# Performance work log

Measured on AMD Instinct MI355X. Metric: run time of the kernel, lower is better.

## Reference

```python
"""One layer of a chunk-causal hybrid streaming-encoder trunk (Hymba-style parallel head groups).

Inputs:
  x          (BATCH, SEQ, D_MODEL)  residual stream
  p          (DEPTH, BATCH, SEQ, PLE_DIM)  per-layer input embeddings
  positions  (BATCH, SEQ) int32     absolute frame positions (streaming offset + index)
  layer parameters stacked along a leading DEPTH axis
Output:
  (BATCH, SEQ, D_MODEL)

Per layer:
  h = RMSNorm_pre(x)
  [sb_q|sb_k|sb_v|sb_gate|c_q|c_kv|k_rope|mla_gate] = h @ W_in      (one combined input projection)
  group A: stick-breaking attention (strictly causal, no positions)  -> head RMSNorm -> * silu(sb_gate)
  group B: multi-head latent attention, low-rank q / kv, decoupled rotary key,
           block-causal chunk mask                                  -> head RMSNorm -> * silu(mla_gate)
  y = concat(A, B) @ W_out                                          (one output projection)
  x = x + RMSNorm_post(y)                                           (sandwich norm)
  x = x + RMSNorm(p[i] @ W_ple) * sigmoid(x @ W_pg + b_pg)          (per-layer input embedding)
"""
import jax, jax.numpy as jnp
from jax import lax
import numpy as np

D_MODEL = 1024
BATCH = 8
SEQ = 4096
DEPTH = 1

CHUNK = 64
Q_BLOCK = 128

HEAD_DIM = 64
N_SB_HEADS = 8
D_SB = N_SB_HEADS * HEAD_DIM
N_MLA_HEADS = 8
QK_NOPE_DIM = 64
QK_ROPE_DIM = 32
V_HEAD_DIM = 64
Q_LORA_RANK = 256
KV_LORA_RANK = 128
D_MLA = N_MLA_HEADS * V_HEAD_DIM
D_MIX = D_SB + D_MLA
ROPE_THETA = 10000.0
PLE_DIM = 256
EPS = 1e-6

IN_SPLITS = (D_SB, D_SB, D_SB, D_SB, Q_LORA_RANK, KV_LORA_RANK, QK_ROPE_DIM, D_MLA)
D_IN = sum(IN_SPLITS)
IN_SPLIT_IDX = tuple(int(v) for v in np.cumsum(IN_SPLITS)[:-1])


def rms_norm(x, g):
    xf = x.astype(jnp.float32)
    y = xf * lax.rsqrt(jnp.mean(xf * xf, axis=-1, keepdims=True) + EPS)
    return (y * g.astype(jnp.float32)).astype(x.dtype)


def head_rms_norm(o, g):
    B, S, H, d = o.shape
    return rms_norm(o, g.reshape(H, d)).reshape(B, S, H * d)


def to_blocks(a):
    B, S = a.shape[:2]
    return a.reshape(B, S // Q_BLOCK, Q_BLOCK, *a.shape[2:]).swapaxes(0, 1)


def from_blocks(a):
    a = a.swapaxes(0, 1)
    return a.reshape(a.shape[0], a.shape[1] * a.shape[2], *a.shape[3:])


def apply_rope(x, positions):
    half = x.shape[-1] // 2
    freq = ROPE_THETA ** (-jnp.arange(half, dtype=jnp.float32) / half)
    ang = positions.astype(jnp.float32)[..., None] * freq
    ang = ang.reshape(ang.shape[:2] + (1,) * (x.ndim - 3) + (half,))
    cos, sin = jnp.cos(ang).astype(x.dtype), jnp.sin(ang).astype(x.dtype)
    x1, x2 = x[..., :half], x[..., half:]
    return jnp.concatenate([x1 * cos - x2 * sin, x2 * cos + x1 * sin], axis=-1)


def stick_breaking_attention(q, k, v):
    S = k.shape[1]
    scale = HEAD_DIM ** -0.5
    key_idx = jnp.arange(S)

    def block(args):
        b_idx, q_blk = args
        z = jnp.einsum('bqhd,bkhd->bhqk', q_blk, k).astype(jnp.float32) * scale
        t_idx = b_idx * Q_BLOCK + jnp.arange(Q_BLOCK)
        past = key_idx[None, :] < t_idx[:, None]
        log_fail = jnp.where(past, jax.nn.log_sigmoid(-z), 0.0)
        suffix = lax.cumsum(log_fail, axis=3, reverse=True) - log_fail
        w = jnp.where(past, jnp.exp(jax.nn.log_sigmoid(z) + suffix), 0.0)
        return jnp.einsum('bhqk,bkhd->bqhd', w.astype(v.dtype), v)

    out = lax.map(block, (jnp.arange(S // Q_BLOCK), to_blocks(q)))
    return from_blocks(out)


def latent_attention(q_nope, q_rope, k_nope, k_rope, v):
    S = k_nope.shape[1]
    scale = (QK_NOPE_DIM + QK_ROPE_DIM) ** -0.5
    key_chunk = jnp.arange(S) // CHUNK

    def block(args):
        b_idx, qn, qr = args
        z = (jnp.einsum('bqhd,bkhd->bhqk', qn, k_nope)
             + jnp.einsum('bqhr,bkr->bhqk', qr, k_rope)).astype(jnp.float32) * scale
        q_chunk = (b_idx * Q_BLOCK + jnp.arange(Q_BLOCK)) // CHUNK
        visible = key_chunk[None, :] <= q_chunk[:, None]
        z = jnp.where(visible, z, -jnp.inf)
        w = jax.nn.softmax(z, axis=-1)
        return jnp.einsum('bhqk,bkhd->bqhd', w.astype(v.dtype), v)

    out = lax.map(block, (jnp.arange(S // Q_BLOCK), to_blocks(q_nope), to_blocks(q_rope)))
    return from_blocks(out)


def setup_inputs(seed: int = 0) -> dict:
    key = jax.random.key(seed)
    ks = jax.random.split(key, 20)

    def w(k, shape, fan_in):
        return jax.random.normal(k, shape, jnp.float32) * fan_in ** -0.5

    def gain(k, n):
        return 1.0 + 0.05 * jax.random.normal(k, (DEPTH, n), jnp.float32)

    x = jax.random.normal(ks[0], (BATCH, SEQ, D_MODEL), jnp.float32)
    p = jax.random.normal(ks[1], (DEPTH, BATCH, SEQ, PLE_DIM), jnp.float32)
    start = jax.random.randint(ks[2], (BATCH, 1), 0, 4096, dtype=jnp.int32)
    positions = start + jnp.arange(SEQ, dtype=jnp.int32)[None, :]
    return {
        'x': x,
        'p': p,
        'positions': positions,
        'norm_pre_g': gain(ks[3], D_MODEL),
        'w_in': w(ks[4], (DEPTH, D_MODEL, D_IN), D_MODEL),
        'q_norm_g': gain(ks[5], Q_LORA_RANK),
        'w_uq': w(ks[6], (DEPTH, Q_LORA_RANK, N_MLA_HEADS * (QK_NOPE_DIM + QK_ROPE_DIM)), Q_LORA_RANK),
        'kv_norm_g': gain(ks[7], KV_LORA_RANK),
        'w_ukv': w(ks[8], (DEPTH, KV_LORA_RANK, N_MLA_HEADS * (QK_NOPE_DIM + V_HEAD_DIM)), KV_LORA_RANK),
        'sb_out_norm_g': gain(ks[9], D_SB),
        'mla_out_norm_g': gain(ks[10], D_MLA),
        'w_out': w(ks[11], (DEPTH, D_MIX, D_MODEL), D_MIX),
        'norm_post_g': gain(ks[12], D_MODEL),
        'w_ple': w(ks[13], (DEPTH, PLE_DIM, D_MODEL), PLE_DIM),
        'ple_norm_g': gain(ks[14], D_MODEL),
        'w_ple_gate': w(ks[15], (DEPTH, D_MODEL, D_MODEL), D_MODEL),
        'b_ple_gate': 0.02 * jax.random.normal(ks[16], (DEPTH, D_MODEL), jnp.float32),
    }


def reference(x, p, positions, norm_pre_g, w_in, q_norm_g, w_uq, kv_norm_g, w_ukv,
              sb_out_norm_g, mla_out_norm_g, w_out, norm_post_g, w_ple, ple_norm_g,
              w_ple_gate, b_ple_gate):
    B, S, _ = x.shape
    for i in range(DEPTH):
        h = rms_norm(x, norm_pre_g[i])
        proj = h @ w_in[i]
        sb_q, sb_k, sb_v, sb_g, c_q, c_kv, k_rope, mla_g = jnp.split(proj, IN_SPLIT_IDX, axis=-1)

        sb_o = stick_breaking_attention(sb_q.reshape(B, S, N_SB_HEADS, HEAD_DIM),
                                        sb_k.reshape(B, S, N_SB_HEADS, HEAD_DIM),
                                        sb_v.reshape(B, S, N_SB_HEADS, HEAD_DIM))
        sb_y = head_rms_norm(sb_o, sb_out_norm_g[i]) * jax.nn.silu(sb_g)

        q = (rms_norm(c_q, q_norm_g[i]) @ w_uq[i]).reshape(B, S, N_MLA_HEADS, QK_NOPE_DIM + QK_ROPE_DIM)
        q_nope, q_rope = q[..., :QK_NOPE_DIM], apply_rope(q[..., QK_NOPE_DIM:], positions)
        kv = (rms_norm(c_kv, kv_norm_g[i]) @ w_ukv[i]).reshape(B, S, N_MLA_HEADS, QK_NOPE_DIM + V_HEAD_DIM)
        k_nope, v = kv[..., :QK_NOPE_DIM], kv[..., QK_NOPE_DIM:]
        k_rope = apply_rope(k_rope, positions)
        mla_o = latent_attention(q_nope, q_rope, k_nope, k_rope, v)
        mla_y = head_rms_norm(mla_o, mla_out_norm_g[i]) * jax.nn.silu(mla_g)

        y = jnp.concatenate([sb_y, mla_y], axis=-1) @ w_out[i]
        x = x + rms_norm(y, norm_post_g[i])

        ple = rms_norm(p[i] @ w_ple[i], ple_norm_g[i])
        x = x + ple * jax.nn.sigmoid(x @ w_ple_gate[i] + b_ple_gate[i])
    return x
```

## Files before the change

### kernel.hip

```cpp
#include <hip/hip_runtime.h>
#include <cstdio>
#include <cstdint>
#include <cmath>
namespace pg8 {
#define PG8_LAS __attribute__((address_space(3)))
typedef unsigned short bf16_t;
typedef short bf16x8 __attribute__((ext_vector_type(8)));
typedef float f32x4 __attribute__((ext_vector_type(4)));
typedef unsigned u32x4 __attribute__((ext_vector_type(4)));
constexpr int BM = 256, BK = 64, HALF = 128, HTB = HALF * BK * 2  , STAGE_BYTES = 8 * HTB, NXCD = 8, WGM = 8;

__host__ __device__ __forceinline__ int lds_byte(int r, int c) { const int st = (r >> 4) * 2 + (c >> 5), rr = r & 15, cc = c & 31, ob = rr * 64 + cc * 2; return st * 1024 + (ob ^ (((ob >> 9) & 1) << 5)); }
__host__ __device__ __forceinline__ void stage_rc(int b, int& R, int& C) { const int st = b / 1024, sb = b % 1024, swz = sb ^ (((sb >> 9) & 1) << 5); R = (st >> 1) * 16 + swz / 64; C = (st & 1) * 32 + (swz % 64) / 2; }
__host__ __device__ __forceinline__ int perm32(int rho) { const int n = rho >> 4, i = rho & 15; return 8 * (i >> 2) + 4 * n + (i & 3); }

struct Unit { int pm, pn; };
struct Gemm { const bf16_t* A; const bf16_t* Bt; int M, N, K; };

struct StaticOrder {
    int nM, nN, nwg, G, c;
    __host__ __device__ void init(int M, int N, int G_, int c_) { nM = M / BM; nN = N / BM; nwg = nM * nN; G = G_; c = c_; }
    __host__ __device__ bool next(int i, Unit& u) const {
        const long L = (long)i * G + c; if (L >= nwg) return false;
        int wgid = (int)L; { const int q = nwg / NXCD, r = nwg % NXCD, xcd = wgid % NXCD, off = wgid / NXCD; wgid = (xcd < r ? xcd * (q + 1) : r * (q + 1) + (xcd - r) * q) + off; }
// ... 290 lines not shown
#undef PG8_MMA
#undef PG8_WAIT_V
#undef PG8_WAIT_L
#undef PG8_BAR
#undef PG8_SCHED
}
}
namespace att {
using bf16x8 = __attribute__((ext_vector_type(8))) short;
using s16x4 = __attribute__((ext_vector_type(4))) short;
using f32x16 = __attribute__((ext_vector_type(16))) float;
using f32x4 = __attribute__((ext_vector_type(4))) float;
using u32x4 = __attribute__((ext_vector_type(4))) unsigned;
typedef unsigned short bf16_t;
#define ALAS __attribute__((address_space(3)))
constexpr int SEQ = 4096, KSLOT = 16384, VSLOT = 8192, NSLOT = 3;
constexpr int L_K = 0, L_V = NSLOT * KSLOT, L_WS = L_V + NSLOT * VSLOT, L_FLAG = L_WS + 8 * 64 * 4, L_OST = L_FLAG + 256, L_END = L_OST + 8 * 8192;
constexpr float kEps = 1e-6f;
constexpr float SB_DONE = 151.0f;
__device__ __forceinline__ int crow(int r, int hi) { return (r & 3) + 8 * (r >> 2) + 4 * hi; }
__device__ __forceinline__ void glds16(const void* gsrc, unsigned lds_dst) { unsigned keep;
    asm volatile("s_mov_b32 %0, m0\n\ts_mov_b32 m0, %2\n\ts_nop 0\n\tglobal_load_lds_dwordx4 %1, off\n\ts_mov_b32 m0, %0" : "=&s"(keep) : "v"(gsrc), "s"(lds_dst) : "memory"); }
typedef float f32x2_t __attribute__((ext_vector_type(2))); typedef __bf16 bf16x2_t __attribute__((ext_vector_type(2)));
__device__ __forceinline__ unsigned cvtpk(float lo, float hi) { f32x2_t v = {lo, hi}; bf16x2_t b = __builtin_convertvector(v, bf16x2_t); return __builtin_bit_cast(unsigned, b); }
#define A_WAIT_BAR(N) asm volatile("s_waitcnt vmcnt(" #N ") lgkmcnt(0)\n\ts_barrier" ::: "memory")

template <int ND0> __device__ __forceinline__ void qkt(f32x16& p0, f32x16& p1, const ALAS char* Kslot, const bf16x8* qr, int r32, int hi) {
    const ALAS char* kb = Kslot + hi * 1024 + r32 * 16;
    p0 = f32x16{}; p1 = f32x16{};
#pragma unroll
    for (int d0 = 0; d0 < ND0; ++d0) {
        const bf16x8 b0 = *(const ALAS bf16x8*)(kb + d0 * 2048);
        const bf16x8 b1 = *(const ALAS bf16x8*)(kb + d0 * 2048 + 512);
        p0 = __builtin_amdgcn_mfma_f32_32x32x16_bf16(b0, qr[d0], p0, 0, 0, 0);
        p1 = __builtin_amdgcn_mfma_f32_32x32x16_bf16(b1, qr[d0], p1, 0, 0, 0);
    }
}
__device__ __forceinline__ void pv(f32x16* o, int vb, bf16x8 pa0, bf16x8 pa1, bf16x8 pa2, bf16x8 pa3) {
#pragma unroll
    for (int d0 = 0; d0 < 2; ++d0) { s16x4 lo[4], hi[4];
#pragma unroll
        for (int ks = 0; ks < 4; ++ks) {
            asm volatile("ds_read_b64_tr_b16 %0,%1 offset:%c2" : "=&v"(lo[ks]) : "v"(vb), "i"(d0 * 4096 + ks * 1024) : "memory");
            asm volatile("ds_read_b64_tr_b16 %0,%1 offset:%c2" : "=&v"(hi[ks]) : "v"(vb), "i"(d0 * 4096 + ks * 1024 + 512) : "memory"); }
        asm volatile("s_waitcnt lgkmcnt(0)" ::: "memory"); __builtin_amdgcn_sched_barrier(0);
#define A_PK(k) (bf16x8){lo[k][0], lo[k][1], lo[k][2], lo[k][3], hi[k][0], hi[k][1], hi[k][2], hi[k][3]}
        o[d0] = __builtin_amdgcn_mfma_f32_32x32x16_bf16(pa0, A_PK(0), o[d0], 0, 0, 0);
        o[d0] = __builtin_amdgcn_mfma_f32_32x32x16_bf16(pa1, A_PK(1), o[d0], 0, 0, 0);
        o[d0] = __builtin_amdgcn_mfma_f32_32x32x16_bf16(pa2, A_PK(2), o[d0], 0, 0, 0);
        o[d0] = __builtin_amdgcn_mfma_f32_32x32x16_bf16(pa3, A_PK(3), o[d0], 0, 0, 0);
#undef A_PK
    }
}
__device__ __forceinline__ float xhalf_sum(float v) { auto rr = __builtin_amdgcn_permlane32_swap(__float_as_uint(v), __float_as_uint(v), false, false); return __uint_as_float(rr[0]) + __uint_as_float(rr[1]); }
__device__ __forceinline__ float xhalf_max(float v) { auto rr = __builtin_amdgcn_permlane32_swap(__float_as_uint(v), __float_as_uint(v), false, false); return fmaxf(__uint_as_float(rr[0]), __uint_as_float(rr[1])); }

template <bool SBK> __device__ __forceinline__ void attn_unit(int b, int h, int qb, const bf16_t* Q, const bf16_t* K, const bf16_t* V, const bf16_t* gate, const float* gnorm, bf16_t* out, int goff, ALAS char* shm) {
    constexpr int DQK = SBK ? 64 : 96, QP = SBK ? 512 : 768, ND0 = DQK / 16;
    const int tid = threadIdx.x, lane = tid & 63, r32 = lane & 31, hi = lane >> 5; const int wid = __builtin_amdgcn_readfirstlane(tid >> 6);
    const long rowbase = (long)b * SEQ; const int q0 = qb * 256;
    const bf16_t* Qw = Q + (rowbase + q0 + wid * 32) * QP + h * DQK;
    const bf16_t* Kh = K + rowbase * QP + h * DQK; const bf16_t* Vh = V + rowbase * 512 + h * 64;
    const unsigned lds0 = (unsigned)(uintptr_t)shm;
    ALAS float* wsf = (ALAS float*)(shm + L_WS) + wid * 64;
    ALAS unsigned* flags = (ALAS unsigned*)(shm + L_FLAG);
    const bf16_t* ksrc = Kh + (long)lane * QP + wid * 8;
    const bf16_t* ksrc2 = Kh + (long)lane * QP + (8 + (wid & 3)) * 8;
    const bf16_t* vsrc = Vh + (long)(16 * (wid & 3) + (lane >> 2)) * 512 + (wid >> 2) * 32 + (lane & 3) * 8;
    const unsigned kdst = lds0 + L_K + wid * 1024, vdst = lds0 + L_V + wid * 1024;
    const int NT = 4 * qb + 4;
    const int tw = 4 * qb + (wid >> 1);
#define A_TILE(i) (SBK ? (NT - 1 - (i)) : (i))
#define A_DMA(i, s) do { const int t_ = A_TILE(i); glds16(ksrc + (long)t_ * 64 * QP, (unsigned)__builtin_amdgcn_readfirstlane(kdst + (s) * KSLOT)); \
        if (!SBK) glds16(ksrc2 + (long)t_ * 64 * QP, (unsigned)__builtin_amdgcn_readfirstlane(kdst + 8192 + (s) * KSLOT)); \
        glds16(vsrc + (long)t_ * 64 * 512, (unsigned)__builtin_amdgcn_readfirstlane(vdst + (s) * VSLOT)); } while (0)
    A_DMA(0, 0); A_DMA(1, 1);
    bf16x8 qr[ND0];
#pragma unroll
    for (int d0 = 0; d0 < ND0; ++d0) qr[d0] = *(const bf16x8*)(Qw + (long)r32 * QP + d0 * 16 + hi * 8);
    f32x16 o[2]; o[0] = f32x16{}; o[1] = f32x16{};
    float m_run = -INFINITY, l_run = 0.f, carry = 0.f;
    const int vb0 = (int)(lds0 + L_V) + ((lane >> 4) & 1) * 32 + (lane & 3) * 8 + (4 * hi + ((lane & 15) >> 2)) * 64;
    int slot = 0;
    for (int i = 0; i < NT; ++i) {
        if (i + 1 < NT) { if (SBK) { A_WAIT_BAR(2); } else { A_WAIT_BAR(3); } } else { A_WAIT_BAR(0); }
        if (SBK && i > 0) {
            const ALAS unsigned* fl = flags + ((i - 1) & 1) * 8; unsigned all = 1u;
#pragma unroll
            for (int w = 0; w < 8; ++w) all &= fl[w];
            if (all) break;
        }
        if (i + 2 < NT) { const int s2 = (slot >= 1) ? slot - 1 : slot + 2; A_DMA(i + 2, s2); }
        const int t = A_TILE(i);
        if (t <= tw) {
            f32x16 p0, p1;
            qkt<ND0>(p0, p1, shm + L_K + slot * KSLOT, qr, r32, hi);
            if (SBK) {
                if (t == tw) { const int qrel = 32 * (wid & 1) + r32;
#pragma unroll
                    for (int r = 0; r < 16; ++r) { const int kv = crow(r, hi); if (kv >= qrel) p0[r] = -INFINITY; if (kv + 32 >= qrel) p1[r] = -INFINITY; } }
                f32x16 s0, s1;
#pragma unroll
                for (int r = 0; r < 16; ++r) {
                    s0[r] = fmaxf(p0[r], 0.f) + __builtin_amdgcn_logf(1.0f + __builtin_amdgcn_exp2f(-fabsf(p0[r])));
                    s1[r] = fmaxf(p1[r], 0.f) + __builtin_amdgcn_logf(1.0f + __builtin_amdgcn_exp2f(-fabsf(p1[r])));
                }
// ... 62 lines not shown
    const long grow0 = rowbase + q0 + wid * 32;
#pragma unroll
    for (int i = 0; i < 4; ++i) {
        const int row = i * 8 + (lane >> 3), ch = lane & 7;
        const f32x4 a = *(const ALAS f32x4*)(stg + row * 64 + ch * 8), c = *(const ALAS f32x4*)(stg + row * 64 + ch * 8 + 4);
        float ss = ((a[0] * a[0] + a[1] * a[1]) + (a[2] * a[2] + a[3] * a[3])) + ((c[0] * c[0] + c[1] * c[1]) + (c[2] * c[2] + c[3] * c[3]));
        ss += __shfl_xor(ss, 1); ss += __shfl_xor(ss, 2); ss += __shfl_xor(ss, 4);
        const float rn = 1.0f / sqrtf(ss * (1.0f / 64.0f) + kEps);
        const size_t off = (size_t)(grow0 + row) * 1024 + goff + h * 64 + ch * 8;
        const u32x4 gv = *(const u32x4*)(gate + off);
        const f32x4 g0 = *(const f32x4*)(gnorm + h * 64 + ch * 8), g1 = *(const f32x4*)(gnorm + h * 64 + ch * 8 + 4);
        float v[8];
#pragma unroll
        for (int e = 0; e < 4; ++e) { v[e] = a[e] * rn * g0[e]; v[4 + e] = c[e] * rn * g1[e]; }
        u32x4 w;
#pragma unroll
        for (int e = 0; e < 4; ++e) { const unsigned gw = gv[e]; w[e] = cvtpk(v[2 * e] * __uint_as_float(gw << 16), v[2 * e + 1] * __uint_as_float(gw & 0xffff0000u)); }
        *(u32x4*)(out + off) = w;
    }
    A_WAIT_BAR(0);
#undef A_TILE
#undef A_DMA
}

constexpr int M_K = 0, M_V = NSLOT * KSLOT, M_WS = M_V + 4 * VSLOT, M_END = M_WS + 8 * 64 * 4;
constexpr float MLA_THR = 8.0f;
#define A_BAR_L() asm volatile("s_waitcnt lgkmcnt(0)\n\ts_barrier" ::: "memory")
__device__ __forceinline__ void mla_unit(int b, int h, int qb, const bf16_t* Q, const bf16_t* K, const bf16_t* V, const bf16_t* gate, const float* gnorm, bf16_t* out, int goff, ALAS char* shm) {
    constexpr int QP = 768, ND0 = 6;
    const int tid = threadIdx.x, lane = tid & 63, r32 = lane & 31, hi = lane >> 5; const int wid = __builtin_amdgcn_readfirstlane(tid >> 6);
    const int grp = wid >> 2;
    const long rowbase = (long)b * SEQ; const int q0 = qb * 256;
    const bf16_t* Qw = Q + (rowbase + q0 + wid * 32) * QP + h * 96;
    const bf16_t* Kh = K + rowbase * QP + h * 96; const bf16_t* Vh = V + rowbase * 512 + h * 64;
    const unsigned lds0 = (unsigned)(uintptr_t)shm;
    ALAS float* wsf = (ALAS float*)(shm + M_WS) + wid * 64;
    const bf16_t* ksrc = Kh + (long)lane * QP + wid * 8;
    const bf16_t* ksrc2 = Kh + (long)lane * QP + (8 + (wid & 3)) * 8;
    const bf16_t* vsrc = Vh + (long)(16 * (wid & 3) + (lane >> 2)) * 512 + (wid >> 2) * 32 + (lane & 3) * 8;
    const unsigned kdst = lds0 + M_K + wid * 1024, vdst = lds0 + M_V + wid * 1024;
    const int NT = 4 * qb + 4, tw = 4 * qb + (wid >> 1);
#define M_DMA(t_) do { const int tt_ = (t_); const int ks_ = tt_ % 3, vs_ = tt_ & 3; glds16(ksrc + (long)tt_ * 64 * QP, (unsigned)__builtin_amdgcn_readfirstlane(kdst + ks_ * KSLOT)); \
        glds16(ksrc2 + (long)tt_ * 64 * QP, (unsigned)__builtin_amdgcn_readfirstlane(kdst + 8192 + ks_ * KSLOT)); \
        glds16(vsrc + (long)tt_ * 64 * 512, (unsigned)__builtin_amdgcn_readfirstlane(vdst + vs_ * VSLOT)); } while (0)
    M_DMA(0); M_DMA(1);
    bf16x8 qr[ND0];
#pragma unroll
    for (int d0 = 0; d0 < ND0; ++d0) qr[d0] = *(const bf16x8*)(Qw + (long)r32 * QP + d0 * 16 + hi * 8);
    f32x16 o[2]; o[0] = f32x16{}; o[1] = f32x16{};
    f32x16 negm = f32x16{}; f32x16 p0 = f32x16{}, p1 = f32x16{};
    u32x4 pw0 = {0u, 0u, 0u, 0u}, pw1 = pw0, pw2 = pw0, pw3 = pw0;
    float m_hat = 0.f, l_run = 0.f; bool need = false;
    const int vb0 = (int)(lds0 + M_V) + ((lane >> 4) & 1) * 32 + (lane & 3) * 8 + (4 * hi + ((lane & 15) >> 2)) * 64;
#define M_BAR_EVEN(t_) do { if ((t_) + 1 < NT) { A_WAIT_BAR(3); } else { A_WAIT_BAR(0); } if ((t_) + 2 < NT) M_DMA((t_) + 2); } while (0)
#define M_STAGE_A(t_, PVON, QKON) do { const int ta_ = (t_); \
        if (PVON) { \
            if (need) { _Pragma("unroll") for (int r = 0; r < 16; ++r) { const float f = wsf[crow(r, hi)]; o[0][r] *= f; o[1][r] *= f; } } \
            pv(o, vb0 + ((ta_ - 1) & 3) * VSLOT, __builtin_bit_cast(bf16x8, pw0), __builtin_bit_cast(bf16x8, pw1), __builtin_bit_cast(bf16x8, pw2), __builtin_bit_cast(bf16x8, pw3)); } \
        if (QKON) { const ALAS char* kb = shm + M_K + (ta_ % 3) * KSLOT + hi * 1024 + r32 * 16; \
            _Pragma("unroll") for (int d0 = 0; d0 < ND0; ++d0) { \
                const bf16x8 b0 = *(const ALAS bf16x8*)(kb + d0 * 2048); const bf16x8 b1 = *(const ALAS bf16x8*)(kb + d0 * 2048 + 512); \
                p0 = __builtin_amdgcn_mfma_f32_32x32x16_bf16(b0, qr[d0], d0 == 0 ? negm : p0, 0, 0, 0); \
                p1 = __builtin_amdgcn_mfma_f32_32x32x16_bf16(b1, qr[d0], d0 == 0 ? negm : p1, 0, 0, 0); } } } while (0)
#define M_STAGE_B(t_, ON) do { const int tb_ = (t_); if (ON) { \
        float a0 = fmaxf(fmaxf(p0[0], p0[1]), p1[0]), a1 = fmaxf(fmaxf(p0[2], p0[3]), p1[1]); a0 = fmaxf(fmaxf(a0, p1[2]), p1[3]); \
        _Pragma("unroll") for (int r = 4; r < 16; r += 4) { a0 = fmaxf(fmaxf(a0, p0[r]), p0[r + 1]); a1 = fmaxf(fmaxf(a1, p0[r + 2]), p0[r + 3]); a0 = fmaxf(fmaxf(a0, p1[r]), p1[r + 1]); a1 = fmaxf(fmaxf(a1, p1[r + 2]), p1[r + 3]); } \
        const float rm = xhalf_max(fmaxf(a0, a1)); \
        need = false; \
        if (tb_ == 0 || __any(rm > MLA_THR)) { \
            const float dl = (tb_ == 0) ? rm : fmaxf(rm, 0.f); \
            m_hat += dl; \
            _Pragma("unroll") for (int r = 0; r < 16; ++r) { p0[r] -= dl; p1[r] -= dl; } \
            _Pragma("unroll") for (int r = 0; r < 16; ++r) negm[r] = -m_hat; \
            if (tb_ > 0) { const float f = __builtin_amdgcn_exp2f(-dl); l_run *= f; if (hi == 0) wsf[r32] = f; need = true; } } \
        float ls0 = 0.f, ls1 = 0.f; \
        _Pragma("unroll") for (int r = 0; r < 16; ++r) { p0[r] = __builtin_amdgcn_exp2f(p0[r]); p1[r] = __builtin_amdgcn_exp2f(p1[r]); ls0 += p0[r]; ls1 += p1[r]; } \
        l_run += ls0 + ls1; \
        pw0 = (u32x4){cvtpk(p0[0], p0[1]), cvtpk(p0[2], p0[3]), cvtpk(p0[4], p0[5]), cvtpk(p0[6], p0[7])}; \
        pw1 = (u32x4){cvtpk(p0[8], p0[9]), cvtpk(p0[10], p0[11]), cvtpk(p0[12], p0[13]), cvtpk(p0[14], p0[15])}; \
        pw2 = (u32x4){cvtpk(p1[0], p1[1]), cvtpk(p1[2], p1[3]), cvtpk(p1[4], p1[5]), cvtpk(p1[6], p1[7])}; \
        pw3 = (u32x4){cvtpk(p1[8], p1[9]), cvtpk(p1[10], p1[11]), cvtpk(p1[12], p1[13]), cvtpk(p1[14], p1[15])}; } } while (0)
    const int tmain = NT - 4;
    if (grp == 0) {
        M_BAR_EVEN(0); M_STAGE_A(0, false, (0 < tmain || 0 <= tw)); A_BAR_L(); M_STAGE_B(0, (0 < tmain || 0 <= tw));
        int t = 1;
        for (; t < tmain; ++t) { M_BAR_EVEN(t); M_STAGE_A(t, true, true); A_BAR_L(); M_STAGE_B(t, true); }
        for (; t <= NT; ++t) { M_BAR_EVEN(t); M_STAGE_A(t, (t - 1 <= tw), (t < NT && t <= tw)); A_BAR_L(); M_STAGE_B(t, (t < NT && t <= tw)); }
    } else {
        M_BAR_EVEN(0); A_BAR_L(); M_STAGE_A(0, false, (0 < tmain || 0 <= tw));
        M_BAR_EVEN(1); M_STAGE_B(0, (0 < tmain || 0 <= tw)); A_BAR_L(); M_STAGE_A(1, (0 <= tw), (1 < tmain || (1 < NT && 1 <= tw)));
        int t = 2;
        for (; t < tmain; ++t) { M_BAR_EVEN(t); M_STAGE_B(t - 1, true); A_BAR_L(); M_STAGE_A(t, true, true); }
        for (; t <= NT; ++t) { M_BAR_EVEN(t); M_STAGE_B(t - 1, (t - 1 <= tw)); A_BAR_L(); M_STAGE_A(t, (t - 1 <= tw), (t < NT && t <= tw)); }
    }
#undef M_BAR_EVEN
#undef M_STAGE_A
#undef M_STAGE_B
    A_WAIT_BAR(0);
    const float lt = xhalf_sum(l_run);
    if (hi == 0) wsf[32 + r32] = lt;
    float rli[16];
#pragma unroll
    for (int r = 0; r < 16; ++r) rli[r] = __builtin_amdgcn_rcpf(wsf[32 + crow(r, hi)]);
    ALAS float* stg = (ALAS float*)shm + wid * 2048;
#pragma unroll
    for (int r = 0; r < 16; ++r) { const int orow = crow(r, hi);
#pragma unroll
        for (int d0 = 0; d0 < 2; ++d0) stg[orow * 64 + d0 * 32 + r32] = o[d0][r] * rli[r]; }
    const long grow0 = rowbase + q0 + wid * 32;
#pragma unroll
    for (int i = 0; i < 4; ++i) {
        const int row = i * 8 + (lane >> 3), ch = lane & 7;
        const f32x4 a = *(const ALAS f32x4*)(stg + row * 64 + ch * 8), c = *(const ALAS f32x4*)(stg + row * 64 + ch * 8 + 4);
        float ss = ((a[0] * a[0] + a[1] * a[1]) + (a[2] * a[2] + a[3] * a[3])) + ((c[0] * c[0] + c[1] * c[1]) + (c[2] * c[2] + c[3] * c[3]));
        ss += __shfl_xor(ss, 1); ss += __shfl_xor(ss, 2); ss += __shfl_xor(ss, 4);
        const float rn = 1.0f / sqrtf(ss * (1.0f / 64.0f) + kEps);
        const size_t off = (size_t)(grow0 + row) * 1024 + goff + h * 64 + ch * 8;
        const u32x4 gv = *(const u32x4*)(gate + off);
        const f32x4 g0 = *(const f32x4*)(gnorm + h * 64 + ch * 8), g1 = *(const f32x4*)(gnorm + h * 64 + ch * 8 + 4);
        float v[8];
#pragma unroll
        for (int e = 0; e < 4; ++e) { v[e] = a[e] * rn * g0[e]; v[4 + e] = c[e] * rn * g1[e]; }
        u32x4 w;
#pragma unroll
        for (int e = 0; e < 4; ++e) { const unsigned gw = gv[e]; w[e] = cvtpk(v[2 * e] * __uint_as_float(gw << 16), v[2 * e + 1] * __uint_as_float(gw & 0xffff0000u)); }
        *(u32x4*)(out + off) = w;
    }
    A_WAIT_BAR(0);
#undef M_DMA
}
}
#include <hip/hip_cooperative_groups.h>
namespace cg = cooperative_groups;
#ifndef MK_N_LAUNCHES
#define MK_N_LAUNCHES 1
#endif
#ifndef REP_MLA
#define REP_MLA 1
#endif
#ifndef REP_SB
#define REP_SB 1
#endif
#ifndef REP_P1
#define REP_P1 1
#endif
#ifndef REP_MISC
#define REP_MISC 1
#endif
#ifndef REP_SYNC
#define REP_SYNC 0
#endif
#ifndef REP_TAIL
#define REP_TAIL 1
#endif
constexpr int NWAVES = 8;
constexpr int N_PHASES = 7;
constexpr int M = 32768, D = 1024, SEQ = 4096, NIN = 2976, NINP = 3072, PLE = 256;
constexpr size_t MiB = 1u << 20;
constexpr size_t WS_A = 0;
constexpr size_t WS_B = 64 * MiB;
constexpr size_t WS_PLE = 128 * MiB;
constexpr size_t WS_SBQ = 192 * MiB, WS_SBK = 224 * MiB, WS_SBV = 256 * MiB;
constexpr size_t WS_MQ = 288 * MiB, WS_MK = 336 * MiB, WS_MV = 384 * MiB;
constexpr size_t WS_PB = 416 * MiB, WS_CQ = 432 * MiB, WS_CKV = 448 * MiB;
constexpr size_t WS_WIN = 464 * MiB;
constexpr size_t WS_WUQ = 470 * MiB;
constexpr size_t WS_WUKV = 471 * MiB;
constexpr size_t WS_WOUT = 472 * MiB;
constexpr size_t WS_WPLE = 474 * MiB;
constexpr size_t WS_WPG = 475 * MiB;
constexpr size_t WS_CS = 477 * MiB;
constexpr size_t WS_RPRE = 481 * MiB;
constexpr size_t WS_RQSS = 482 * MiB;
constexpr size_t WS_RKVSS = 483 * MiB;
constexpr size_t WS_YSS = 484 * MiB;
constexpr size_t WS_PSS = 486 * MiB;
constexpr size_t WS_RY = 488 * MiB, WS_RP = 489 * MiB;
constexpr size_t WS_CTL = 490 * MiB, CTL_ZERO_BYTES = 16384;
constexpr size_t WS_END = 491 * MiB;
constexpr int MISC_OFF = 147456 - 256;
constexpr int LDS_BYTES = 147456;
static_assert(WS_SBK - WS_SBQ == 32 * MiB && WS_SBV - WS_SBK == 32 * MiB, "EpiProj addresses SBK/SBV relative to SBQ");
static_assert(att::L_END <= MISC_OFF && pg8::STAGE_BYTES <= MISC_OFF, "control words");
static_assert(att::M_END <= MISC_OFF, "LDS map");
static_assert(att::L_END <= LDS_BYTES && pg8::STAGE_BYTES <= LDS_BYTES, "LDS map");

typedef unsigned short bf16;
typedef unsigned v4u __attribute__((ext_vector_type(4)));
typedef unsigned v2u __attribute__((ext_vector_type(2)));
typedef float f32x4 __attribute__((ext_vector_type(4)));
#define LAS __attribute__((address_space(3)))
__device__ __forceinline__ unsigned f2bf(float f) { unsigned u = __builtin_bit_cast(unsigned, f); return (u + 0x7fffu + ((u >> 16) & 1u)) >> 16; }
__device__ __forceinline__ unsigned pk2(float lo, float hi) { return f2bf(lo) | (f2bf(hi) << 16); }
__device__ __forceinline__ float wave_sum(float v) {
#pragma unroll
    for (int o = 1; o < 64; o <<= 1) v += __shfl_xor(v, o);
    return v;
}
__device__ __forceinline__ void transpose_item(const float* W, int K, int N, bf16* WT, int ldk, const float* gain, LAS float* scr, int item, int lane) {
    const int nblk = N / 32, kb = item / nblk, nb = item % nblk, k0 = 64 * kb, n0 = 32 * nb;
#pragma unroll 8
    for (int i = 0; i < 32; ++i) { const int kk = 2 * i + (lane >> 5); const float gk = gain ? gain[k0 + kk] : 1.0f; scr[kk * 33 + (lane & 31)] = W[(size_t)(k0 + kk) * N + n0 + (lane & 31)] * gk; }
    asm volatile("s_waitcnt lgkmcnt(0)" ::: "memory");
    const int c = lane & 7;
#pragma unroll
    for (int j = 0; j < 4; ++j) { const int n = (lane >> 3) + 8 * j; const LAS float* s = scr + (8 * c) * 33 + n;
        v4u o; o.x = pk2(s[0 * 33], s[1 * 33]); o.y = pk2(s[2 * 33], s[3 * 33]); o.z = pk2(s[4 * 33], s[5 * 33]); o.w = pk2(s[6 * 33], s[7 * 33]);
        *(v4u*)(WT + (size_t)(n0 + n) * ldk + k0 + 8 * c) = o; }
    asm volatile("s_waitcnt lgkmcnt(0)" ::: "memory");
}

#define XB_TMO      128
#define XB_XCNT(j)  (256  + 64 * (j))
#define XB_XSUB(j)  (1280 + 64 * (j))
#define XB_XGEN(j)  (2304 + 64 * (j))
#define XB_TOP      3328
#define XB_TOPGEN   3392
#define XCD_BAR_WORDS 3456
#define XB_SPIN_CAP (1u << 18)

__device__ __forceinline__ unsigned xb_ld(unsigned* p)              { return __hip_atomic_load(p, __ATOMIC_RELAXED, __HIP_MEMORY_SCOPE_AGENT); }
__device__ __forceinline__ unsigned xb_add(unsigned* p, unsigned v) { return __hip_atomic_fetch_add(p, v, __ATOMIC_RELAXED, __HIP_MEMORY_SCOPE_AGENT); }
__device__ __forceinline__ unsigned xb_xcc_id() { return (unsigned)__builtin_amdgcn_s_getreg((3 << 11) | 20) & 0xFu; }
#define XB_SPIN(cond, bar) do { unsigned _sp = 0; while (cond) { __builtin_amdgcn_s_sleep(1); \
    if ((++_sp & 255u) == 0u) { if (xb_ld(&(bar)[XB_TMO])) break; if (_sp > XB_SPIN_CAP) { atomicAdd(&(bar)[XB_TMO], 1u); break; } } } } while (0)

struct XcdBarrier {
    unsigned* bar; unsigned x;
    volatile LAS unsigned* st;
};

__device__ __forceinline__ XcdBarrier xcd_barrier_post(unsigned* bar, volatile LAS unsigned* st) {
    XcdBarrier b; b.bar = bar; b.x = xb_xcc_id(); b.st = st;
    if (threadIdx.x == 0) (void)xb_add(&bar[XB_XCNT(b.x)], 1u);
    return b;
}
__device__ __forceinline__ void xcd_barrier_complete(unsigned* bar, unsigned x, unsigned& nloc, unsigned& nx) {
// ... 109 lines not shown
        for (int i = gt; i < M * PLE / 4; i += NGT) { const f32x4 v = *((const f32x4*)pin + i); *((v2u*)PB + i) = (v2u){pk2(v[0], v[1]), pk2(v[2], v[3])}; }
    }
    SEAM(0);

    if (IN(1)) {
        { pg8::Gemm g{XB, WIN, M, NINP, 1024}; pg8::StaticOrder S; S.init(M, NINP, G, bx);
          pg8::EpiProj E{SBQ, SBK, SBV, GATE, CQ, CKV, MK, RQSS, RKVSS, RPRE, CS};
          pg8::gemm_phase<pg8::EpiProj, pg8::StaticOrder, true, true>((PG8_LAS unsigned char*)lds, g, S, E); }
#if REP_P1 > 1
        { pg8::Gemm g{XB, WIN, M, NINP, 1024}; pg8::StaticOrder S; S.init(M, NINP, G, bx);
          pg8::EpiProj E{SBQ, SBK, SBV, GATE, CQ, CKV, MK, RQSS, RKVSS, RPRE, CS};
          pg8::gemm_phase<pg8::EpiProj, pg8::StaticOrder, true, true>((PG8_LAS unsigned char*)lds, g, S, E); }
#endif
        { pg8::Gemm g{PB, WPLE, M, 1024, opq(256)}; pg8::StaticOrder S; S.init(M, 1024, G, bx);
          pg8::EpiStat E{PLEB, PSS};
          pg8::gemm_phase<pg8::EpiStat, pg8::StaticOrder, true, true>((PG8_LAS unsigned char*)lds, g, S, E); }
#if REP_MISC > 1
        { pg8::Gemm g{PB, WPLE, M, 1024, opq(256)}; pg8::StaticOrder S; S.init(M, 1024, G, bx);
          pg8::EpiStat E{PLEB, PSS};
          pg8::gemm_phase<pg8::EpiStat, pg8::StaticOrder, true, true>((PG8_LAS unsigned char*)lds, g, S, E); }
#endif
    }
    SEAM(1);

    if (IN(2)) {
        { pg8::Gemm g{CQ, WUQ, M, 768, opq(256)}; pg8::StaticOrder S; S.init(M, 768, G, bx);
          pg8::EpiQ E{MQ, RQSS, CS};
          pg8::gemm_phase<pg8::EpiQ, pg8::StaticOrder, true, true>((PG8_LAS unsigned char*)lds, g, S, E); }
        { pg8::Gemm g{CKV, WUKV, M, 1024, opq(256)}; pg8::StaticOrder S; S.init(M, 1024, G, bx);
          pg8::EpiKV E{MK, MV, RKVSS};
          pg8::gemm_phase<pg8::EpiKV, pg8::StaticOrder, true, true>((PG8_LAS unsigned char*)lds, g, S, E); }
#if REP_MISC > 1
        { pg8::Gemm g{CQ, WUQ, M, 768, opq(256)}; pg8::StaticOrder S; S.init(M, 768, G, bx);
          pg8::EpiQ E{MQ, RQSS, CS};
          pg8::gemm_phase<pg8::EpiQ, pg8::StaticOrder, true, true>((PG8_LAS unsigned char*)lds, g, S, E); }
        { pg8::Gemm g{CKV, WUKV, M, 1024, opq(256)}; pg8::StaticOrder S; S.init(M, 1024, G, bx);
          pg8::EpiKV E{MK, MV, RKVSS};
          pg8::gemm_phase<pg8::EpiKV, pg8::StaticOrder, true, true>((PG8_LAS unsigned char*)lds, g, S, E); }
#endif
    }
    SEAM(2);

    if (IN(3)) {
        __attribute__((address_space(3))) char* shm = (__attribute__((address_space(3))) char*)lds;
        for (int rep = 0; rep < REP_MLA; ++rep)
        for (int idx = vcu; idx < 1024; idx += G) {
            const int j = idx >> 8, v = idx & 255, bh = v >> 2, s = v & 3;
            const int qb = (j == 0) ? 15 - s : (j == 1) ? s : (j == 2) ? 8 + s : 7 - s;
            att::mla_unit(bh >> 3, bh & 7, qb, MQ, MK, MV, GATE, g_mla, MIX, 512, shm);
        }
        for (int rep = 0; rep < REP_SB; ++rep)
        for (int idx = vcu; idx < 1024; idx += G) {
            const int bh = idx >> 4, qb = idx & 15;
            att::attn_unit<true>(bh >> 3, bh & 7, qb, SBQ, SBK, SBV, GATE, g_sb, MIX, 0, shm);
        }
    }
    SEAM(3);
    for (int rs_ = 0; rs_ < REP_SYNC; ++rs_) xcd_barrier(bar);

    if (IN(4)) {
        {
        pg8::Gemm g{MIX, WOUT, M, 1024, 1024}; pg8::StaticOrder S; S.init(M, 1024, G, bx);
        pg8::EpiStat E{YB, YSS};
        pg8::gemm_phase<pg8::EpiStat, pg8::StaticOrder, true, true>((PG8_LAS unsigned char*)lds, g, S, E);
        }
#if REP_TAIL > 1
        {
        pg8::Gemm g{MIX, WOUT, M, 1024, 1024}; pg8::StaticOrder S; S.init(M, 1024, G, bx);
        pg8::EpiStat E{YB, YSS};
        pg8::gemm_phase<pg8::EpiStat, pg8::StaticOrder, true, true>((PG8_LAS unsigned char*)lds, g, S, E);
        }
#endif
    }
    SEAM(4);

    if (IN(5)) {
        for (int rep = 0; rep < REP_TAIL; ++rep)
        for (int m = gw; m < M; m += NGW) {
            float sv = (lane < 16) ? YSS[(size_t)m * 16 + lane] : ((lane < 32) ? PSS[(size_t)m * 16 + lane - 16] : 0.f);
            sv += __shfl_xor(sv, 1); sv += __shfl_xor(sv, 2); sv += __shfl_xor(sv, 4); sv += __shfl_xor(sv, 8);
            const float sy = __shfl(sv, 0), sp = __shfl(sv, 16);
            const float ry = 1.0f / sqrtf(sy * (1.0f / 1024.0f) + 1e-6f), rp = 1.0f / sqrtf(sp * (1.0f / 1024.0f) + 1e-6f);
            if (lane == 0) { RY[m] = ry; RP[m] = rp; }
            const f32x4* xr = (const f32x4*)(x + (size_t)m * D) + lane; const v2u* yr = (const v2u*)(YB + (size_t)m * D) + lane; const f32x4* gr = (const f32x4*)g_post + lane;
            v2u* o8 = (v2u*)(X1B + (size_t)m * D) + lane;
#pragma unroll
            for (int j = 0; j < 4; ++j) { const f32x4 xv = xr[64 * j], gv = gr[64 * j]; const v2u yw = yr[64 * j];
                const float y0 = __uint_as_float(yw.x << 16), y1 = __uint_as_float(yw.x & 0xffff0000u), y2 = __uint_as_float(yw.y << 16), y3 = __uint_as_float(yw.y & 0xffff0000u);
                o8[64 * j] = (v2u){pk2(xv[0] + y0 * ry * gv[0], xv[1] + y1 * ry * gv[1]), pk2(xv[2] + y2 * ry * gv[2], xv[3] + y3 * ry * gv[3])}; }
        }
    }
    SEAM(5);

    if (IN(6)) {
        {
        pg8::Gemm g{X1B, WPG, M, 1024, 1024}; pg8::StaticOrder S; S.init(M, 1024, G, bx);
        pg8::EpiFinal E{x, YB, PLEB, RY, RP, g_post, g_ple, b_pg, args.out};
        pg8::gemm_phase<pg8::EpiFinal, pg8::StaticOrder, true, true>((PG8_LAS unsigned char*)lds, g, S, E);
        }
#if REP_TAIL > 1
        {
        pg8::Gemm g{X1B, WPG, M, 1024, 1024}; pg8::StaticOrder S; S.init(M, 1024, G, bx);
        pg8::EpiFinal E{x, YB, PLEB, RY, RP, g_post, g_ple, b_pg, args.out};
        pg8::gemm_phase<pg8::EpiFinal, pg8::StaticOrder, true, true>((PG8_LAS unsigned char*)lds, g, S, E);
        }
#endif
    }
// ... 30 lines not shown
```

Before: 1.101 ms.

## Add early-exit stick-breaking attention unit and interleave MLA PV/QK MFMAs

Replaces the stick-breaking attention path with a new sb_unit that walks key tiles backward from the diagonal, keeping a running stick-breaking carry per row. Once every wave's carry has underflowed below a tiny threshold, it stops early, so far-past tiles with negligible weight are skipped. Separately, the MLA main loop gets a hand-scheduled stage that interleaves V transpose reads, K loads, PV MFMAs and QK MFMAs using sched barriers to overlap LDS latency with matrix work. The early exit is an approximation that depends on how small the attention weights get. The manual scheduling raises register pressure.

Measured after the change: 1.031 ms. -6.4%, faster.

```diff
diff --git a/kernel.hip b/kernel.hip
--- a/kernel.hip
+++ b/kernel.hip
@@ -366,6 +366,8 @@
 #undef A_PK
     }
 }
+typedef short v4i16_t __attribute__((ext_vector_type(4)));
+__device__ __forceinline__ s16x4 vtr(const ALAS char* p) { return __builtin_bit_cast(s16x4, __builtin_amdgcn_ds_read_tr16_b64_v4i16((ALAS v4i16_t*)p)); }
 __device__ __forceinline__ float xhalf_sum(float v) { auto rr = __builtin_amdgcn_permlane32_swap(__float_as_uint(v), __float_as_uint(v), false, false); return __uint_as_float(rr[0]) + __uint_as_float(rr[1]); }
 __device__ __forceinline__ float xhalf_max(float v) { auto rr = __builtin_amdgcn_permlane32_swap(__float_as_uint(v), __float_as_uint(v), false, false); return fmaxf(__uint_as_float(rr[0]), __uint_as_float(rr[1])); }
 
@@ -534,8 +536,30 @@
     u32x4 pw0 = {0u, 0u, 0u, 0u}, pw1 = pw0, pw2 = pw0, pw3 = pw0;
     float m_hat = 0.f, l_run = 0.f; bool need = false;
     const int vb0 = (int)(lds0 + M_V) + ((lane >> 4) & 1) * 32 + (lane & 3) * 8 + (4 * hi + ((lane & 15) >> 2)) * 64;
+    const int voff = ((lane >> 4) & 1) * 32 + (lane & 3) * 8 + (4 * hi + ((lane & 15) >> 2)) * 64;
 #define M_BAR_EVEN(t_) do { if ((t_) + 1 < NT) { A_WAIT_BAR(3); } else { A_WAIT_BAR(0); } if ((t_) + 2 < NT) M_DMA((t_) + 2); } while (0)
-#define M_STAGE_A(t_, PVON, QKON) do { const int ta_ = (t_); \
+#define M_KLD(d0) do { kf_[2 * (d0)] = *(const ALAS bf16x8*)(kb_ + (d0) * 2048); kf_[2 * (d0) + 1] = *(const ALAS bf16x8*)(kb_ + (d0) * 2048 + 512); } while (0)
+#define M_QK(d0) do { p0 = __builtin_amdgcn_mfma_f32_32x32x16_bf16(kf_[2 * (d0)], qr[d0], (d0) == 0 ? negm : p0, 0, 0, 0); p1 = __builtin_amdgcn_mfma_f32_32x32x16_bf16(kf_[2 * (d0) + 1], qr[d0], (d0) == 0 ? negm : p1, 0, 0, 0); } while (0)
+#define M_STAGE_A(t_) do { const int ta_ = (t_); \
+        const ALAS char* vp_ = shm + M_V + ((ta_ - 1) & 3) * VSLOT + voff; const ALAS char* kb_ = shm + M_K + (ta_ % 3) * KSLOT + hi * 1024 + r32 * 16; \
+        s16x4 vl_[4], vh_[4]; bf16x8 kf_[12]; \
+        _Pragma("unroll") for (int ks = 0; ks < 4; ++ks) { vl_[ks] = vtr(vp_ + ks * 1024); vh_[ks] = vtr(vp_ + ks * 1024 + 512); } \
+        M_KLD(0); M_KLD(1); \
+        __builtin_amdgcn_sched_barrier(0); \
+        if (need) { _Pragma("unroll") for (int r = 0; r < 16; ++r) { const float f = wsf[crow(r, hi)]; o[0][r] *= f; o[1][r] *= f; } } \
+        _Pragma("unroll") for (int ks = 0; ks < 4; ++ks) o[0] = __builtin_amdgcn_mfma_f32_32x32x16_bf16(M_PA(ks), M_VF(ks), o[0], 0, 0, 0); \
+        __builtin_amdgcn_sched_barrier(0); \
+        M_KLD(2); M_KLD(3); \
+        __builtin_amdgcn_sched_barrier(0); \
+        M_QK(0); M_QK(1); \
+        __builtin_amdgcn_sched_barrier(0); \
+        _Pragma("unroll") for (int ks = 0; ks < 4; ++ks) { vl_[ks] = vtr(vp_ + 4096 + ks * 1024); vh_[ks] = vtr(vp_ + 4096 + ks * 1024 + 512); } \
+        M_KLD(4); M_KLD(5); \
+        __builtin_amdgcn_sched_barrier(0); \
+        M_QK(2); M_QK(3); M_QK(4); M_QK(5); \
+        _Pragma("unroll") for (int ks = 0; ks < 4; ++ks) o[1] = __builtin_amdgcn_mfma_f32_32x32x16_bf16(M_PA(ks), M_VF(ks), o[1], 0, 0, 0); } while (0)
+      \
+#define M_STAGE_A_SW(t_, PVON, QKON) do { const int ta_ = (t_); \
         if (PVON) { \
             if (need) { _Pragma("unroll") for (int r = 0; r < 16; ++r) { const float f = wsf[crow(r, hi)]; o[0][r] *= f; o[1][r] *= f; } } \
             pv(o, vb0 + ((ta_ - 1) & 3) * VSLOT, __builtin_bit_cast(bf16x8, pw0), __builtin_bit_cast(bf16x8, pw1), __builtin_bit_cast(bf16x8, pw2), __builtin_bit_cast(bf16x8, pw3)); } \
@@ -544,6 +568,8 @@
                 const bf16x8 b0 = *(const ALAS bf16x8*)(kb + d0 * 2048); const bf16x8 b1 = *(const ALAS bf16x8*)(kb + d0 * 2048 + 512); \
                 p0 = __builtin_amdgcn_mfma_f32_32x32x16_bf16(b0, qr[d0], d0 == 0 ? negm : p0, 0, 0, 0); \
                 p1 = __builtin_amdgcn_mfma_f32_32x32x16_bf16(b1, qr[d0], d0 == 0 ? negm : p1, 0, 0, 0); } } } while (0)
+#define M_PA(k) ((k) == 0 ? __builtin_bit_cast(bf16x8, pw0) : (k) == 1 ? __builtin_bit_cast(bf16x8, pw1) : (k) == 2 ? __builtin_bit_cast(bf16x8, pw2) : __builtin_bit_cast(bf16x8, pw3))
+#define M_VF(i) (bf16x8){vl_[i][0], vl_[i][1], vl_[i][2], vl_[i][3], vh_[i][0], vh_[i][1], vh_[i][2], vh_[i][3]}
 #define M_STAGE_B(t_, ON) do { const int tb_ = (t_); if (ON) { \
         float a0 = fmaxf(fmaxf(p0[0], p0[1]), p1[0]), a1 = fmaxf(fmaxf(p0[2], p0[3]), p1[1]); a0 = fmaxf(fmaxf(a0, p1[2]), p1[3]); \
         _Pragma("unroll") for (int r = 4; r < 16; r += 4) { a0 = fmaxf(fmaxf(a0, p0[r]), p0[r + 1]); a1 = fmaxf(fmaxf(a1, p0[r + 2]), p0[r + 3]); a0 = fmaxf(fmaxf(a0, p1[r]), p1[r + 1]); a1 = fmaxf(fmaxf(a1, p1[r + 2]), p1[r + 3]); } \
@@ -564,20 +590,25 @@
         pw3 = (u32x4){cvtpk(p1[8], p1[9]), cvtpk(p1[10], p1[11]), cvtpk(p1[12], p1[13]), cvtpk(p1[14], p1[15])}; } } while (0)
     const int tmain = NT - 4;
     if (grp == 0) {
-        M_BAR_EVEN(0); M_STAGE_A(0, false, (0 < tmain || 0 <= tw)); A_BAR_L(); M_STAGE_B(0, (0 < tmain || 0 <= tw));
+        M_BAR_EVEN(0); M_STAGE_A_SW(0, false, true); A_BAR_L(); M_STAGE_B(0, true);
         int t = 1;
-        for (; t < tmain; ++t) { M_BAR_EVEN(t); M_STAGE_A(t, true, true); A_BAR_L(); M_STAGE_B(t, true); }
-        for (; t <= NT; ++t) { M_BAR_EVEN(t); M_STAGE_A(t, (t - 1 <= tw), (t < NT && t <= tw)); A_BAR_L(); M_STAGE_B(t, (t < NT && t <= tw)); }
+        for (; t < tmain; ++t) { M_BAR_EVEN(t); M_STAGE_A(t); A_BAR_L(); M_STAGE_B(t, true); }
+        for (; t <= NT; ++t) { M_BAR_EVEN(t); M_STAGE_A_SW(t, (t - 1 <= tw), (t < NT && t <= tw)); A_BAR_L(); M_STAGE_B(t, (t < NT && t <= tw)); }
     } else {
-        M_BAR_EVEN(0); A_BAR_L(); M_STAGE_A(0, false, (0 < tmain || 0 <= tw));
-        M_BAR_EVEN(1); M_STAGE_B(0, (0 < tmain || 0 <= tw)); A_BAR_L(); M_STAGE_A(1, (0 <= tw), (1 < tmain || (1 < NT && 1 <= tw)));
+        M_BAR_EVEN(0); A_BAR_L(); M_STAGE_A_SW(0, false, true);
+        M_BAR_EVEN(1); M_STAGE_B(0, true); A_BAR_L(); M_STAGE_A_SW(1, true, true);
         int t = 2;
-        for (; t < tmain; ++t) { M_BAR_EVEN(t); M_STAGE_B(t - 1, true); A_BAR_L(); M_STAGE_A(t, true, true); }
-        for (; t <= NT; ++t) { M_BAR_EVEN(t); M_STAGE_B(t - 1, (t - 1 <= tw)); A_BAR_L(); M_STAGE_A(t, (t - 1 <= tw), (t < NT && t <= tw)); }
+        for (; t < tmain; ++t) { M_BAR_EVEN(t); M_STAGE_B(t - 1, true); A_BAR_L(); M_STAGE_A(t); }
+        for (; t <= NT; ++t) { M_BAR_EVEN(t); M_STAGE_B(t - 1, (t - 1 <= tw)); A_BAR_L(); M_STAGE_A_SW(t, (t - 1 <= tw), (t < NT && t <= tw)); }
     }
 #undef M_BAR_EVEN
 #undef M_STAGE_A
+#undef M_STAGE_A_SW
 #undef M_STAGE_B
+#undef M_PA
+#undef M_KLD
+#undef M_QK
+#undef M_VF
     A_WAIT_BAR(0);
     const float lt = xhalf_sum(l_run);
     if (hi == 0) wsf[32 + r32] = lt;
@@ -610,6 +641,109 @@
     }
     A_WAIT_BAR(0);
 #undef M_DMA
+}
+
+constexpr int S_RING = 0, S_FLAG = 131072, S_END = 131072 + 256;
+__device__ __forceinline__ void sb_unit(int b, int h, int qb, const bf16_t* Q, const bf16_t* K, const bf16_t* V, const bf16_t* gate, const float* gnorm, bf16_t* out, int goff, ALAS char* shm) {
+    constexpr int QP = 512;
+    const int tid = threadIdx.x, lane = tid & 63, r32 = lane & 31, hi = lane >> 5; const int wid = __builtin_amdgcn_readfirstlane(tid >> 6);
+    const int pair = wid >> 1, e2 = wid & 1;
+    const long rowbase = (long)b * SEQ; const int q0 = qb * 256;
+    const bf16_t* Qw = Q + (rowbase + q0 + wid * 32) * QP + h * 64;
+    const bf16_t* Kh = K + rowbase * QP + h * 64; const bf16_t* Vh = V + rowbase * 512 + h * 64;
+    const unsigned lds0 = (unsigned)(uintptr_t)shm;
+    ALAS unsigned* flags = (ALAS unsigned*)(shm + S_FLAG);
+    const int td = 4 * qb + pair;
+    const bf16_t* ksrc = Kh + (long)lane * QP + (4 * e2) * 8;
+    const bf16_t* vsrc = Vh + (long)(lane >> 2) * 512 + e2 * 32 + (lane & 3) * 8;
+    const unsigned ring = lds0 + S_RING + pair * 32768;
+    const unsigned kdst = ring + (4 * e2) * 1024, vdst = ring + 8192 + (4 * e2) * 1024;
+#define S_DMA(t_, s_) do { const int tt_ = (t_) < 0 ? 0 : (t_); const unsigned so_ = (unsigned)(s_) * 16384u; \
+        _Pragma("unroll") for (int c = 0; c < 4; ++c) glds16(ksrc + (long)tt_ * 64 * QP + c * 8, (unsigned)__builtin_amdgcn_readfirstlane(kdst + so_ + c * 1024)); \
+        _Pragma("unroll") for (int c = 0; c < 4; ++c) glds16(vsrc + ((long)tt_ * 64 + 16 * c) * 512, (unsigned)__builtin_amdgcn_readfirstlane(vdst + so_ + c * 1024)); } while (0)
+    S_DMA(td, 0);
+    bf16x8 qr[4];
+#pragma unroll
+    for (int d0 = 0; d0 < 4; ++d0) qr[d0] = *(const bf16x8*)(Qw + (long)r32 * QP + d0 * 16 + hi * 8);
+    f32x16 o[2]; o[0] = f32x16{}; o[1] = f32x16{};
+    float carry = 1.0f;
+    const int vb0 = (int)ring + 8192 + ((lane >> 4) & 1) * 32 + (lane & 3) * 8 + (4 * hi + ((lane & 15) >> 2)) * 64;
+    const int qrel = 32 * e2 + r32;
+    const int NI = 4 * qb + 4;
+    for (int i = 0; i < NI; ++i) {
+        A_WAIT_BAR(0);
+        if (i > 0) { const ALAS unsigned* fl = flags + ((i - 1) & 1) * 8; unsigned all = 1u;
+#pragma unroll
+            for (int w = 0; w < 8; ++w) all &= fl[w];
+            if (all) break; }
+        const int t = td - i, slot = i & 1;
+        if (i + 1 < NI) S_DMA(t - 1, slot ^ 1);
+        bool done = true;
+        if (t >= 0) {
+            f32x16 p0, p1;
+            qkt<4>(p0, p1, shm + S_RING + pair * 32768 + slot * 16384, qr, r32, hi);
+            if (i == 0) {
+#pragma unroll
+                for (int r = 0; r < 16; ++r) { const int kv = crow(r, hi); if (kv >= qrel) p0[r] = -INFINITY; if (kv + 32 >= qrel) p1[r] = -INFINITY; } }
+            f32x16 u0, u1;
+#pragma unroll
+            for (int r = 0; r < 16; ++r) { u0[r] = __builtin_amdgcn_rcpf(1.0f + __builtin_amdgcn_exp2f(p0[r])); u1[r] = __builtin_amdgcn_rcpf(1.0f + __builtin_amdgcn_exp2f(p1[r])); }
+            float lo_[8], up_[8];
+#pragma unroll
+            for (int i4 = 0; i4 < 8; ++i4) {
+                const float bp = (i4 < 4) ? ((u0[4 * i4] * u0[4 * i4 + 1]) * (u0[4 * i4 + 2] * u0[4 * i4 + 3])) : ((u1[4 * i4 - 16] * u1[4 * i4 - 15]) * (u1[4 * i4 - 14] * u1[4 * i4 - 13]));
+                auto rr = __builtin_amdgcn_permlane32_swap(__float_as_uint(bp), __float_as_uint(bp), false, false);
+                lo_[i4] = __uint_as_float(rr[0]); up_[i4] = __uint_as_float(rr[1]);
+            }
+            float run = carry;
+#pragma unroll
+            for (int i4 = 7; i4 >= 0; --i4) {
+                float c = (hi == 0) ? run * up_[i4] : run;
+#pragma unroll
+                for (int e = 3; e >= 0; --e) {
+                    if (i4 < 4) { const float uu = u0[4 * i4 + e]; p0[4 * i4 + e] = (1.0f - uu) * c; c *= uu; }
+                    else { const float uu = u1[4 * i4 - 16 + e]; p1[4 * i4 - 16 + e] = (1.0f - uu) * c; c *= uu; }
+                }
+                run *= lo_[i4] * up_[i4];
+            }
+            carry = run;
+            u32x4 pw0, pw1, pw2, pw3;
+            pw0 = (u32x4){cvtpk(p0[0], p0[1]), cvtpk(p0[2], p0[3]), cvtpk(p0[4], p0[5]), cvtpk(p0[6], p0[7])};
+            pw1 = (u32x4){cvtpk(p0[8], p0[9]), cvtpk(p0[10], p0[11]), cvtpk(p0[12], p0[13]), cvtpk(p0[14], p0[15])};
+            pw2 = (u32x4){cvtpk(p1[0], p1[1]), cvtpk(p1[2], p1[3]), cvtpk(p1[4], p1[5]), cvtpk(p1[6], p1[7])};
+            pw3 = (u32x4){cvtpk(p1[8], p1[9]), cvtpk(p1[10], p1[11]), cvtpk(p1[12], p1[13]), cvtpk(p1[14], p1[15])};
+            pv(o, vb0 + slot * 16384, __builtin_bit_cast(bf16x8, pw0), __builtin_bit_cast(bf16x8, pw1), __builtin_bit_cast(bf16x8, pw2), __builtin_bit_cast(bf16x8, pw3));
+            done = __all(carry < 1.0e-37f) || (t == 0);
+        }
+        if (lane == 0) flags[(i & 1) * 8 + wid] = done ? 1u : 0u;
+    }
+    A_WAIT_BAR(0);
+    ALAS float* stg = (ALAS float*)shm + wid * 2048;
+#pragma unroll
+    for (int r = 0; r < 16; ++r) { const int orow = crow(r, hi);
+#pragma unroll
+        for (int d0 = 0; d0 < 2; ++d0) stg[orow * 64 + d0 * 32 + r32] = o[d0][r]; }
+    const long grow0 = rowbase + q0 + wid * 32;
+#pragma unroll
+    for (int i = 0; i < 4; ++i) {
+        const int row = i * 8 + (lane >> 3), ch = lane & 7;
+        const f32x4 a = *(const ALAS f32x4*)(stg + row * 64 + ch * 8), c = *(const ALAS f32x4*)(stg + row * 64 + ch * 8 + 4);
+        float ss = ((a[0] * a[0] + a[1] * a[1]) + (a[2] * a[2] + a[3] * a[3])) + ((c[0] * c[0] + c[1] * c[1]) + (c[2] * c[2] + c[3] * c[3]));
+        ss += __shfl_xor(ss, 1); ss += __shfl_xor(ss, 2); ss += __shfl_xor(ss, 4);
+        const float rn = 1.0f / sqrtf(ss * (1.0f / 64.0f) + kEps);
+        const size_t off = (size_t)(grow0 + row) * 1024 + goff + h * 64 + ch * 8;
+        const u32x4 gv = *(const u32x4*)(gate + off);
+        const f32x4 g0 = *(const f32x4*)(gnorm + h * 64 + ch * 8), g1 = *(const f32x4*)(gnorm + h * 64 + ch * 8 + 4);
+        float v[8];
+#pragma unroll
+        for (int e = 0; e < 4; ++e) { v[e] = a[e] * rn * g0[e]; v[4 + e] = c[e] * rn * g1[e]; }
+        u32x4 w;
+#pragma unroll
+        for (int e = 0; e < 4; ++e) { const unsigned gw = gv[e]; w[e] = cvtpk(v[2 * e] * __uint_as_float(gw << 16), v[2 * e + 1] * __uint_as_float(gw & 0xffff0000u)); }
+        *(u32x4*)(out + off) = w;
+    }
+    A_WAIT_BAR(0);
+#undef S_DMA
 }
 }
 #include <hip/hip_cooperative_groups.h>
@@ -664,7 +798,7 @@
 constexpr int LDS_BYTES = 147456;
 static_assert(WS_SBK - WS_SBQ == 32 * MiB && WS_SBV - WS_SBK == 32 * MiB, "EpiProj addresses SBK/SBV relative to SBQ");
 static_assert(att::L_END <= MISC_OFF && pg8::STAGE_BYTES <= MISC_OFF, "control words");
-static_assert(att::M_END <= MISC_OFF, "LDS map");
+static_assert(att::M_END <= MISC_OFF && att::S_END <= MISC_OFF, "LDS map");
 static_assert(att::L_END <= LDS_BYTES && pg8::STAGE_BYTES <= LDS_BYTES, "LDS map");
 
 typedef unsigned short bf16;
@@ -880,7 +1014,7 @@
         for (int rep = 0; rep < REP_SB; ++rep)
         for (int idx = vcu; idx < 1024; idx += G) {
             const int bh = idx >> 4, qb = idx & 15;
-            att::attn_unit<true>(bh >> 3, bh & 7, qb, SBQ, SBK, SBV, GATE, g_sb, MIX, 0, shm);
+            att::sb_unit(bh >> 3, bh & 7, qb, SBQ, SBK, SBV, GATE, g_sb, MIX, 0, shm);
         }
     }
     SEAM(3);
```
